# Kernel tuning notes

Hardware: AMD Instinct MI355X
Metric: run time of the kernel (lower is better)

## Reference

```python
import jax, jax.numpy as jnp
from jax import lax

D_MODEL = 1024
BATCH = 8
SEQ = 4096
DEPTH = 4

GRID_W = 64
CTX_LEN = 256
HEAD_DIM = 64
MIX_WIDTH = D_MODEL
CONV_WIDTH_A = D_MODEL // 4
RWKV_WIDTH = 3 * D_MODEL // 8
LRU_WIDTH = MIX_WIDTH - CONV_WIDTH_A - RWKV_WIDTH
RWKV_HEADS = RWKV_WIDTH // HEAD_DIM
LRU_BLOCKS = LRU_WIDTH // HEAD_DIM
W_LORA = 64
A_LORA = 64
G_LORA = 128
RWKV_COLS = 3 * RWKV_WIDTH + W_LORA + A_LORA + G_LORA
IN_COLS = 3 * CONV_WIDTH_A + RWKV_COLS + 2 * LRU_WIDTH
D_FF = 2816
LRU_C = 8.0
LRU_CONV = 4
NORM_EPS = 1e-6
GN_EPS = 64e-5


def rmsnorm(x, g):
    xf = x.astype(jnp.float32)
    y = xf * lax.rsqrt(jnp.mean(xf * xf, axis=-1, keepdims=True) + NORM_EPS)
    return (y * g.astype(jnp.float32)).astype(x.dtype)


def adaln(cvec, w, b):
    return jnp.split(jax.nn.silu(cvec) @ w + b, 9, axis=-1)


def modulate(h, shift, scale):
    return h * (1.0 + scale) + shift


def macaron_ffn(s, m, g, w_gu, w_down):
    h = modulate(rmsnorm(s, g), m[0], m[1])
    gate, up = jnp.split(h @ w_gu, 2, axis=-1)
    return s + 0.5 * m[2] * ((jax.nn.silu(gate) * up) @ w_down)


def shift_seq(u, o):
    if o == 0:
        return u
    t_len = u.shape[-2]
    pad = [(0, 0)] * u.ndim
    if o > 0:
        pad[-2] = (0, o)
        return jnp.pad(u, pad)[..., o:o + t_len, :]
    pad[-2] = (-o, 0)
    return jnp.pad(u, pad)[..., :t_len, :]


def dwconv(u, w, offsets):
    out = w[0] * shift_seq(u, offsets[0])
    for j in range(1, len(offsets)):
        out = out + w[j] * shift_seq(u, offsets[j])
    return out


def to_col_major(t, rows):
    b, s, ch = t.shape
    return t.reshape(b, rows, GRID_W, ch).transpose(0, 2, 1, 3).reshape(b, s, ch)


def from_col_major(t, rows):
    b, s, ch = t.shape
    return t.reshape(b, GRID_W, rows, ch).transpose(0, 2, 1, 3).reshape(b, s, ch)


def short_conv_mixer(p, conv_w, line_len):
    bg, cg, xin = jnp.split(p, 3, axis=-1)
    u = cg * xin
    b, t_len, ch = u.shape
    u = u.reshape(b, t_len // line_len, line_len, ch)
    y = dwconv(u, conv_w, (-1, 0, 1)).reshape(b, t_len, ch)
    return bg * y


def rwkv_scan(s0, r, w, k, v, kk, a, reverse):
    def step(s, inp):
        r_t, w_t, k_t, v_t, kk_t, a_t = inp
        sa = jnp.einsum('bhvk,bhk->bhv', s, -kk_t)
        s = (s * w_t[:, :, None, :] + sa[..., None] * (kk_t * a_t)[:, :, None, :]
             + v_t[..., None] * k_t[:, :, None, :])
        return s, jnp.einsum('bhvk,bhk->bhv', s, r_t)
    xs = tuple(jnp.moveaxis(t, 1, 0) for t in (r, w, k, v, kk, a))
    s_fin, y = lax.scan(step, s0, xs, reverse=reverse)
    return s_fin, jnp.moveaxis(y, 0, 1)


def rwkv_mixer(p, mu, w0, w2, a0, a2, g2, k_k, k_a, r_k, lnx_g, lnx_b, init):
    dt = p.dtype
    bsz, t_len, _ = p.shape
    R = RWKV_WIDTH
    p = p + mu[0] * (shift_seq(p, -1) - p) + mu[1] * (shift_seq(p, 1) - p)
    r, k, v, dw, da, dg = jnp.split(p, [R, 2 * R, 3 * R, 3 * R + W_LORA, 3 * R + W_LORA + A_LORA], axis=-1)

    def heads(t):
        return t.astype(jnp.float32).reshape(bsz, t_len, RWKV_HEADS, HEAD_DIM)

    g = jax.nn.sigmoid(dg) @ g2
    kk = heads(k * k_k)
    kk = kk * lax.rsqrt(jnp.sum(kk * kk, axis=-1, keepdims=True) + 1e-12)
    rh, vh = heads(r), heads(v)
    rk = r_k.astype(jnp.float32).reshape(RWKV_HEADS, HEAD_DIM)
    tw = jnp.tanh(dw)
    ys, bonuses, finals = [], [], []
    for d in range(2):
        w_log = -jax.nn.softplus(-(w0[d] + tw @ w2[d]).astype(jnp.float32)) - 0.5
        decay = jnp.exp(-jnp.exp(w_log))
        a = jax.nn.sigmoid(a0[d] + da @ a2[d])
        kd = heads(k * (1.0 + (a - 1.0) * k_a))
        s_fin, y = rwkv_scan(init[d], rh, heads(decay), kd, vh, kk, heads(a), reverse=(d == 1))
        ys.append(y)
        bonuses.append(jnp.sum(rh * kd * rk, axis=-1, keepdims=True) * vh)
        finals.append(s_fin)
    y_sum = ys[0] + ys[1]
    mean = jnp.mean(y_sum, axis=-1, keepdims=True)
    var = jnp.mean(jnp.square(y_sum - mean), axis=-1, keepdims=True)
    gn = ((y_sum - mean) * lax.rsqrt(var + GN_EPS)).reshape(bsz, t_len, R) * lnx_g + lnx_b
    out = (gn + (bonuses[0] + bonuses[1]).reshape(bsz, t_len, R)) * g
    return out.astype(dt), (finals[0], finals[1])


def block_diag(u, w):
    b, t_len, _ = u.shape
    ub = u.reshape(b, t_len, LRU_BLOCKS, HEAD_DIM)
    return jnp.einsum('btni,nij->btnj', ub, w).reshape(b, t_len, LRU_WIDTH)


def _lru_combine(e1, e2):
    a1, b1 = e1
    a2, b2 = e2
    return a1 * a2, a2 * b1 + b2


def rglru_mixer(p, conv_w, conv_b, w_r, b_r, w_i, b_i, lam, init):
    dt = p.dtype
    xr, gr = jnp.split(p, 2, axis=-1)
    hs, finals = [], []
    for d, offs in enumerate(((-3, -2, -1, 0), (0, 1, 2, 3))):
        u = dwconv(xr, conv_w[d], offs) + conv_b[d]
        rg = jax.nn.sigmoid(block_diag(u, w_r[d]) + b_r[d])
        ig = jax.nn.sigmoid(block_diag(u, w_i[d]) + b_i[d])
        log_a = -LRU_C * (jax.nn.softplus(-lam[d]) * rg).astype(jnp.float32)
        a = jnp.exp(log_a)
        bterm = jnp.sqrt(-jnp.expm1(2.0 * log_a)) * (ig * u).astype(jnp.float32)
        a_cum, h = lax.associative_scan(_lru_combine, (a, bterm), reverse=(d == 1), axis=1)
        h = h + a_cum * init[d][:, None, :]
        hs.append(h)
        finals.append(h[:, -1] if d == 0 else h[:, 0])
    out = jax.nn.gelu(gr) * (hs[0] + hs[1]).astype(dt)
    return out, (finals[0], finals[1])


def token_mixers(p, line_len, conv_a, rwkv_params, lru_params, rwkv_init, lru_init):
    pa, pb, pc = jnp.split(p, [3 * CONV_WIDTH_A, 3 * CONV_WIDTH_A + RWKV_COLS], axis=-1)
    ya = short_conv_mixer(pa, conv_a, line_len)
    yb, rwkv_fin = rwkv_mixer(pb, *rwkv_params, rwkv_init)
    yc, lru_fin = rglru_mixer(pc, *lru_params, lru_init)
    return jnp.concatenate([ya, yb, yc], axis=-1), rwkv_fin, lru_fin


def setup_inputs(seed: int = 0) -> dict:
    key = jax.random.key(seed)
    ks = iter(jax.random.split(key, 48))
    L, D, R, LW = DEPTH, D_MODEL, RWKV_WIDTH, LRU_WIDTH

    def nrm(shape, scale):
        return jax.random.normal(next(ks), shape, jnp.float32) * scale

    def uni(shape, lo, hi):
        return jax.random.uniform(next(ks), shape, jnp.float32, lo, hi)

    lam_a = uni((L, 2, LW), 0.9, 0.999)
    return {
        'x': nrm((BATCH, SEQ, D), 1.0),
        'c': nrm((BATCH, D), 1.0),
        'ctx': nrm((BATCH, CTX_LEN, D), 1.0),
        'c_ctx': nrm((D,), 1.0),
        'w_mod': nrm((L, D, 9 * D), 0.5 * D ** -0.5),
        'b_mod': nrm((L, 9 * D), 0.01),
        'g_ffn1': 1.0 + nrm((L, D), 0.05),
        'w_gu1': nrm((L, D, 2 * D_FF), D ** -0.5),
        'w_down1': nrm((L, D_FF, D), D_FF ** -0.5),
        'g_mix': 1.0 + nrm((L, D), 0.05),
        'w_in': nrm((L, D, IN_COLS), D ** -0.5),
        'conv_a': nrm((L, 3, CONV_WIDTH_A), 3 ** -0.5),
        'rwkv_mu': uni((L, 2, RWKV_COLS), 0.0, 0.5),
        'rwkv_w0': uni((L, 2, R), -4.0, 1.0),
        'rwkv_w2': nrm((L, 2, W_LORA, R), 0.5 * W_LORA ** -0.5),
        'rwkv_a0': nrm((L, 2, R), 0.5),
        'rwkv_a2': nrm((L, 2, A_LORA, R), 0.5 * A_LORA ** -0.5),
        'rwkv_g2': nrm((L, G_LORA, R), G_LORA ** -0.5),
        'rwkv_kk': 0.85 + nrm((L, R), 0.05),
        'rwkv_ka': 1.0 + nrm((L, R), 0.05),
        'rwkv_rk': nrm((L, R), 0.1),
        'rwkv_lnx_g': 1.0 + nrm((L, R), 0.05),
        'rwkv_lnx_b': nrm((L, R), 0.01),
        'lru_conv_w': nrm((L, 2, LRU_CONV, LW), LRU_CONV ** -0.5),
        'lru_conv_b': nrm((L, 2, LW), 0.01),
        'lru_w_r': nrm((L, 2, LRU_BLOCKS, HEAD_DIM, HEAD_DIM), HEAD_DIM ** -0.5),
        'lru_b_r': nrm((L, 2, LW), 0.01),
        'lru_w_i': nrm((L, 2, LRU_BLOCKS, HEAD_DIM, HEAD_DIM), HEAD_DIM ** -0.5),
        'lru_b_i': nrm((L, 2, LW), 0.01),
        'lru_lam': jnp.log(lam_a) - jnp.log1p(-lam_a),
        'w_out': nrm((L, MIX_WIDTH, D), MIX_WIDTH ** -0.5),
        'g_ffn2': 1.0 + nrm((L, D), 0.05),
        'w_gu2': nrm((L, D, 2 * D_FF), D ** -0.5),
        'w_down2': nrm((L, D_FF, D), D_FF ** -0.5),
        'g_final': 1.0 + nrm((D,), 0.05),
    }


def reference(x, c, ctx, c_ctx, w_mod, b_mod, g_ffn1, w_gu1, w_down1, g_mix, w_in, conv_a,
              rwkv_mu, rwkv_w0, rwkv_w2, rwkv_a0, rwkv_a2, rwkv_g2, rwkv_kk, rwkv_ka, rwkv_rk,
              rwkv_lnx_g, rwkv_lnx_b, lru_conv_w, lru_conv_b, lru_w_r, lru_b_r, lru_w_i, lru_b_i,
              lru_lam, w_out, g_ffn2, w_gu2, w_down2, g_final):
    bsz = x.shape[0]
    rows = x.shape[1] // GRID_W
    s_ctx = ctx
    for l in range(DEPTH):
        last = l == DEPTH - 1
        m_lat = [t[:, None, :] for t in adaln(c, w_mod[l], b_mod[l])]
        m_ctx = adaln(c_ctx, w_mod[l], b_mod[l])
        x = macaron_ffn(x, m_lat[0:3], g_ffn1[l], w_gu1[l], w_down1[l])
        s_ctx = macaron_ffn(s_ctx, m_ctx[0:3], g_ffn1[l], w_gu1[l], w_down1[l])
        p_ctx = modulate(rmsnorm(s_ctx, g_mix[l]), m_ctx[3], m_ctx[4]) @ w_in[l]
        p_lat = modulate(rmsnorm(x, g_mix[l]), m_lat[3], m_lat[4]) @ w_in[l]
        col_major = l % 2 == 1
        if col_major:
            p_lat = to_col_major(p_lat, rows)
        line_len = rows if col_major else GRID_W
        rwkv_p = (rwkv_mu[l], rwkv_w0[l], rwkv_w2[l], rwkv_a0[l], rwkv_a2[l], rwkv_g2[l],
                  rwkv_kk[l], rwkv_ka[l], rwkv_rk[l], rwkv_lnx_g[l], rwkv_lnx_b[l])
        lru_p = (lru_conv_w[l], lru_conv_b[l], lru_w_r[l], lru_b_r[l], lru_w_i[l], lru_b_i[l], lru_lam[l])
        rwkv_zero = jnp.zeros((bsz, RWKV_HEADS, HEAD_DIM, HEAD_DIM), jnp.float32)
        lru_zero = jnp.zeros((bsz, LRU_WIDTH), jnp.float32)
        y_ctx, rwkv_fin, lru_fin = token_mixers(p_ctx, s_ctx.shape[1], conv_a[l], rwkv_p, lru_p,
                                                (rwkv_zero, rwkv_zero), (lru_zero, lru_zero))
        y_lat, _, _ = token_mixers(p_lat, line_len, conv_a[l], rwkv_p, lru_p, rwkv_fin, lru_fin)
        if col_major:
            y_lat = from_col_major(y_lat, rows)
        x = x + m_lat[5] * (y_lat @ w_out[l])
        x = macaron_ffn(x, m_lat[6:9], g_ffn2[l], w_gu2[l], w_down2[l])
        if not last:
            s_ctx = s_ctx + m_ctx[5] * (y_ctx @ w_out[l])
            s_ctx = macaron_ffn(s_ctx, m_ctx[6:9], g_ffn2[l], w_gu2[l], w_down2[l])
    return rmsnorm(x, g_final)
```

## Files before the change

### kernel.hip

```cpp
#include <hip/hip_runtime.h>
#include <hip/hip_cooperative_groups.h>
#include <cstdio>
#include <cstdint>
namespace cg = cooperative_groups;
namespace pg8 {
#define PG8_LAS __attribute__((address_space(3)))
typedef unsigned short bf16_t;
typedef short bf16x8 __attribute__((ext_vector_type(8)));
typedef float f32x4 __attribute__((ext_vector_type(4)));
typedef unsigned u32x4 __attribute__((ext_vector_type(4)));
constexpr int BM = 256, BK = 64, HALF = 128, HTB = HALF * BK * 2  , STAGE_BYTES = 8 * HTB, NXCD = 8, WGM = 8;

__host__ __device__ __forceinline__ int lds_byte(int r, int c) { const int st = (r >> 4) * 2 + (c >> 5), rr = r & 15, cc = c & 31, ob = rr * 64 + cc * 2; return st * 1024 + (ob ^ (((ob >> 9) & 1) << 5)); }
__host__ __device__ __forceinline__ void stage_rc(int b, int& R, int& C) { const int st = b / 1024, sb = b % 1024, swz = sb ^ (((sb >> 9) & 1) << 5); R = (st >> 1) * 16 + swz / 64; C = (st & 1) * 32 + (swz % 64) / 2; }
__host__ __device__ __forceinline__ int perm32(int rho) { const int n = rho >> 4, i = rho & 15; return 8 * (i >> 2) + 4 * n + (i & 3); }

struct Unit { int pm, pn; };
struct Gemm { const bf16_t* A; const bf16_t* Bt; int M, N, K; };

struct StaticOrder {
    int nM, nN, nwg, G, c;
    __host__ __device__ void init(int M, int N, int G_, int c_) { nM = M / BM; nN = N / BM; nwg = nM * nN; G = G_; c = c_; }
    __host__ __device__ bool next(int i, Unit& u) const {
        const long L = (long)i * G + c; if (L >= nwg) return false;
// ... 160 lines not shown
enum { I_X = 0, I_C, I_CTX, I_CCTX, I_WMOD, I_BMOD, I_GFFN1, I_WGU1, I_WDOWN1, I_GMIX, I_WIN, I_CONVA, I_MU, I_W0, I_W2, I_A0, I_A2, I_G2, I_KK, I_KA, I_RK,
       I_LNG, I_LNB, I_LCW, I_LCB, I_LWR, I_LBR, I_LWI, I_LBI, I_LAM, I_WOUT, I_GFFN2, I_WGU2, I_WDOWN2, I_GFINAL, N_IN };

struct Args { const float* in[N_IN]; float* out; unsigned char* ws; int ph_lo, ph_hi; };
typedef const __attribute__((address_space(4))) Args* CArgsP;

__device__ __forceinline__ float bf2f(unsigned h) { return __builtin_bit_cast(float, h << 16); }
__device__ __forceinline__ unsigned f2bf(float f) { unsigned u = __builtin_bit_cast(unsigned, f); return (u + 0x7fffu + ((u >> 16) & 1u)) >> 16; }
__device__ __forceinline__ unsigned pk2(float lo, float hi) { unsigned r; asm("v_cvt_pk_bf16_f32 %0, %1, %2" : "=v"(r) : "v"(lo), "v"(hi)); return r; }
__device__ __forceinline__ void unpack8(v4u p, float* o) {
    o[0] = __builtin_bit_cast(float, p.x << 16); o[1] = __builtin_bit_cast(float, p.x & 0xffff0000u);
    o[2] = __builtin_bit_cast(float, p.y << 16); o[3] = __builtin_bit_cast(float, p.y & 0xffff0000u);
    o[4] = __builtin_bit_cast(float, p.z << 16); o[5] = __builtin_bit_cast(float, p.z & 0xffff0000u);
    o[6] = __builtin_bit_cast(float, p.w << 16); o[7] = __builtin_bit_cast(float, p.w & 0xffff0000u);
}
__device__ __forceinline__ v4u pack8(const float* v) { v4u o; o.x = pk2(v[0], v[1]); o.y = pk2(v[2], v[3]); o.z = pk2(v[4], v[5]); o.w = pk2(v[6], v[7]); return o; }
template <int CTRL> __device__ __forceinline__ float dppf(float v) { return __builtin_bit_cast(float, __builtin_amdgcn_update_dpp(0, __builtin_bit_cast(int, v), CTRL, 0xF, 0xF, true)); }
__device__ __forceinline__ float wave_sum(float v) {
    v += dppf<0xB1>(v); v += dppf<0x4E>(v); v += dppf<0x141>(v); v += dppf<0x140>(v);
    const float a = __builtin_bit_cast(float, __builtin_amdgcn_readlane(__builtin_bit_cast(int, v), 0)), b = __builtin_bit_cast(float, __builtin_amdgcn_readlane(__builtin_bit_cast(int, v), 16));
    const float c = __builtin_bit_cast(float, __builtin_amdgcn_readlane(__builtin_bit_cast(int, v), 32)), d = __builtin_bit_cast(float, __builtin_amdgcn_readlane(__builtin_bit_cast(int, v), 48));
    return (a + b) + (c + d);
}
__device__ __forceinline__ float sigmoidf_(float x) { return 1.0f / (1.0f + __expf(-x)); }
__device__ __forceinline__ float siluf_(float x) { return x / (1.0f + __expf(-x)); }
__device__ __forceinline__ float softplusf_(float z) { return fmaxf(z, 0.f) + log1pf(__expf(-fabsf(z))); }
__device__ __forceinline__ float tanh_fast(float x) { const float e = __expf(2.0f * fminf(fmaxf(x, -15.f), 15.f)); return 1.0f - 2.0f * __builtin_amdgcn_rcpf(e + 1.0f); }
__device__ __forceinline__ float gelu_tanh(float x) { const float u = 0.7978845608028654f * (x + 0.044715f * x * x * x); return 0.5f * x * (1.0f + tanh_fast(u)); }
__device__ __forceinline__ float reduce16(float x) { x += dppf<0xB1>(x); x += dppf<0x4E>(x); x += dppf<0x141>(x); x += dppf<0x140>(x); return x; }
__device__ __forceinline__ float reduce8(float x) { x += dppf<0xB1>(x); x += dppf<0x4E>(x); x += dppf<0x141>(x); return x; }
__device__ __forceinline__ int row_of(int b, int q, int odd) {
    if (q < CTX) return MLAT + b * CTX + q;
    const int s = q - CTX; const int t = odd ? (((s & 63) << 6) | (s >> 6)) : s;
    return b * SEQ + t;
}

struct EpiSwiGLU {
    static constexpr bool PERM = true, AFTER_DRAIN = false;
    bf16* O;
    __device__ __forceinline__ void operator()(const pg8::f32x4 (&acc)[2][2][4][2], const pg8::Unit& u, int wr, int wc, int fr, int fq) const {
        const int row0 = u.pm * 256 + wr * 64 + fr, col0 = u.pn * 128 + wc * 32 + 8 * fq;
#pragma unroll
        for (int ai = 0; ai < 2; ++ai)
#pragma unroll
            for (int m = 0; m < 4; ++m) {
                float o[8];
#pragma unroll
                for (int n = 0; n < 2; ++n)
// ... 51 lines not shown
struct EpiLora {
    static constexpr bool PERM = true, AFTER_DRAIN = false;
    const float* w0; const float* a0; const float* ka; const bf16* kt; const bf16* kk; bf16* scb; bf16* P; int odd;
    __device__ __forceinline__ void operator()(const pg8::f32x4 (&acc)[2][2][4][2], const pg8::Unit& u, int wr, int wc, int fr, int fq) const {
        asm volatile("" : "+v"(fr), "+v"(fq));
#pragma unroll
        for (int bj = 0; bj < 2; ++bj) {
            const int half = __builtin_amdgcn_readfirstlane(u.pn * 2 + bj), kind = half / 3, c = (half - kind * 3) * 128 + wc * 32 + 8 * fq;
            if (kind >= 5) continue;
#pragma unroll
            for (int ai = 0; ai < 2; ++ai)
#pragma unroll
                for (int m = 0; m < 4; ++m) {
                    const int pos = u.pm * 256 + ai * 128 + wr * 64 + m * 16 + fr;
                    float v[8];
#pragma unroll
                    for (int n = 0; n < 2; ++n)
#pragma unroll
                        for (int j = 0; j < 4; ++j) v[n * 4 + j] = acc[ai][bj][m][n][j];
                    if (kind < 2) {
                        const f32x4 q0 = *(const f32x4*)(w0 + kind * 384 + c), q1 = *(const f32x4*)(w0 + kind * 384 + c + 4);
                        const float p0[8] = {q0.x, q0.y, q0.z, q0.w, q1.x, q1.y, q1.z, q1.w};
#pragma unroll
                        for (int e = 0; e < 8; ++e) { const float wl = p0[e] + v[e]; const float sp = fmaxf(-wl, 0.f) + __logf(1.0f + __expf(-fabsf(wl)));
                            v[e] = 1.0f - __expf(-__expf(-sp - 0.5f)); }
                        *(v4u*)(scb + (size_t)(7 + kind) * SC_ELEMS + (size_t)pos * RW + c) = pack8(v);
                    } else if (kind < 4) {
                        const f32x4 q0 = *(const f32x4*)(a0 + (kind - 2) * 384 + c), q1 = *(const f32x4*)(a0 + (kind - 2) * 384 + c + 4);
                        const float p0[8] = {q0.x, q0.y, q0.z, q0.w, q1.x, q1.y, q1.z, q1.w};
#pragma unroll
                        for (int e = 0; e < 8; ++e) v[e] = sigmoidf_(p0[e] + v[e]);
                        {   float kkv[8]; unpack8(*(const v4u*)(kk + (size_t)pos * RW + c), kkv);
#pragma unroll
                            for (int e = 0; e < 8; ++e) kkv[e] *= v[e];
                            *(v4u*)(scb + (size_t)(5 + kind - 2) * SC_ELEMS + (size_t)pos * RW + c) = pack8(kkv); }
                        {   float kv[8]; unpack8(*(const v4u*)(kt + (size_t)pos * RW + c), kv);
                            const f32x4 r0 = *(const f32x4*)(ka + c), r1 = *(const f32x4*)(ka + c + 4);
                            const float p1[8] = {r0.x, r0.y, r0.z, r0.w, r1.x, r1.y, r1.z, r1.w};
#pragma unroll
                            for (int e = 0; e < 8; ++e) kv[e] *= (1.0f + (v[e] - 1.0f) * p1[e]);
                            *(v4u*)(scb + (size_t)(3 + kind - 2) * SC_ELEMS + (size_t)pos * RW + c) = pack8(kv); }
                    } else {
                        const int b = pos / QLEN, q = pos - b * QLEN;
                        *(v4u*)(P + (size_t)row_of(b, q, odd) * INCP + PC_G + c) = pack8(v);
                    }
                    asm volatile("" ::: "memory");
                }
        }
// ... 24 lines not shown
        for (int r = 0; r < 9; ++r) { acc[r][0] = 0.f; acc[r][1] = 0.f; }
#pragma unroll 8
        for (int kk = 0; kk < 128; ++kk) {
            const int k = wave * 128 + kk;
            const f32x2 w = *(const f32x2*)(Wp + (size_t)k * 9216);
#pragma unroll
            for (int r = 0; r < 9; ++r) { const float s = sl[r * 1024 + k]; acc[r][0] += s * w.x; acc[r][1] += s * w.y; }
        }
#pragma unroll
        for (int r = 0; r < 9; ++r) { part[(wave * 9 + r) * 128 + lane * 2] = acc[r][0]; part[(wave * 9 + r) * 128 + lane * 2 + 1] = acc[r][1]; }
        __syncthreads();
        for (int o = tid; o < 1152; o += NTHR) {
            const int r = o >> 7, cc = o & 127; float s = A->in[I_BMOD][l * 9216 + cgp * 128 + cc];
#pragma unroll
            for (int w8 = 0; w8 < 8; ++w8) s += part[(w8 * 9 + r) * 128 + cc];
            W.mods[(size_t)(l * 9 + r) * 9216 + cgp * 128 + cc] = s;
        }
        __syncthreads();
    }
}

__device__ __forceinline__ void transpose_item(const float* Wsrc, int K, int N, bf16* WT, int kb, int n0, int drow0, LAS float* scr, int lane) {
    const int k0 = 64 * kb;
#pragma unroll 8
    for (int i = 0; i < 32; ++i) { const int kk = 2 * i + (lane >> 5); scr[kk * 33 + (lane & 31)] = Wsrc[(size_t)(k0 + kk) * N + n0 + (lane & 31)]; }
    asm volatile("s_waitcnt lgkmcnt(0)" ::: "memory");
    const int c = lane & 7;
#pragma unroll
    for (int j = 0; j < 4; ++j) { const int n = (lane >> 3) + 8 * j; const LAS float* s = scr + (8 * c) * 33 + n;
        v4u o; o.x = pk2(s[0 * 33], s[1 * 33]); o.y = pk2(s[2 * 33], s[3 * 33]); o.z = pk2(s[4 * 33], s[5 * 33]); o.w = pk2(s[6 * 33], s[7 * 33]);
        *(v4u*)(WT + (size_t)(drow0 + n) * K + k0 + 8 * c) = o; }
    asm volatile("s_waitcnt lgkmcnt(0)" ::: "memory");
}
__device__ __forceinline__ int gu_drow(int n0) { return n0 < DFF ? 256 * (n0 >> 7) + (n0 & 127) : 256 * ((n0 - DFF) >> 7) + 128 + ((n0 - DFF) & 127); }
__device__ __forceinline__ void convert_phase(const int bx, const int G, CArgsP A, const WS& W, int l, LAS unsigned char* lds, int lane, int wave) {
    LAS float* scr = (LAS float*)(lds + wave * 16384);
    const int gw = bx * NWAVES + wave, NGW = G * NWAVES;
    constexpr int I_GU = (D / 64) * (2 * DFF / 32), I_DN = (DFF / 64) * (D / 32), I_IN = (D / 64) * (INC / 32), I_OUT = (D / 64) * (D / 32);
    constexpr int NITEMS = 2 * I_GU + 2 * I_DN + I_IN + I_OUT;
    for (int it = gw; it < NITEMS; it += NGW) {
        int r = it;
        if (r < I_GU) { const int nblk = 2 * DFF / 32, kb = r / nblk, n0 = (r % nblk) * 32; transpose_item(A->in[I_WGU1] + (size_t)l * D * 2 * DFF, D, 2 * DFF, W.wt + WT_GU1, kb, n0, gu_drow(n0), scr, lane); continue; } r -= I_GU;
        if (r < I_GU) { const int nblk = 2 * DFF / 32, kb = r / nblk, n0 = (r % nblk) * 32; transpose_item(A->in[I_WGU2] + (size_t)l * D * 2 * DFF, D, 2 * DFF, W.wt + WT_GU2, kb, n0, gu_drow(n0), scr, lane); continue; } r -= I_GU;
        if (r < I_DN) { const int nblk = D / 32, kb = r / nblk, n0 = (r % nblk) * 32; transpose_item(A->in[I_WDOWN1] + (size_t)l * DFF * D, DFF, D, W.wt + WT_DOWN1, kb, n0, n0, scr, lane); continue; } r -= I_DN;
        if (r < I_DN) { const int nblk = D / 32, kb = r / nblk, n0 = (r % nblk) * 32; transpose_item(A->in[I_WDOWN2] + (size_t)l * DFF * D, DFF, D, W.wt + WT_DOWN2, kb, n0, n0, scr, lane); continue; } r -= I_DN;
        if (r < I_IN) { const int nblk = INC / 32, kb = r / nblk, n0 = (r % nblk) * 32; transpose_item(A->in[I_WIN] + (size_t)l * D * INC, D, INC, W.wt + WT_IN, kb, n0, n0, scr, lane); continue; } r -= I_IN;
        { const int nblk = D / 32, kb = r / nblk, n0 = (r % nblk) * 32; transpose_item(A->in[I_WOUT] + (size_t)l * D * D, D, D, W.wt + WT_OUT, kb, n0, n0, scr, lane); }
    }
    for (int idx = (bx * NWAVES + wave) * 64 + lane; idx < LORA_N * LORA_K; idx += G * NTHR) {
        const int n = idx % LORA_N, k = idx / LORA_N, kind = n / 384, c = n - kind * 384;
        float v = 0.f;
        if (kind < 2) { if (k < 64) v = A->in[I_W2][((size_t)(l * 2 + kind) * 64 + k) * RW + c]; }
        else if (kind < 4) { if (k >= 64 && k < 128) v = A->in[I_A2][((size_t)(l * 2 + kind - 2) * 64 + (k - 64)) * RW + c]; }
        else if (kind == 4) { if (k >= 128) v = A->in[I_G2][((size_t)l * 128 + (k - 128)) * RW + c]; }
        W.wt[WT_LORA + (size_t)n * LORA_K + k] = (bf16)f2bf(v);
    }
}

__device__ __forceinline__ void norm_phase(const int bx, const int G, const float* lat, const float* ctxp, const float* g, const float* mods_l, int ishift, int iscale, bf16* H, int nrows, int lane, int wave) {
    const int gw = bx * NWAVES + wave, NGW = G * NWAVES;
    for (int r = gw; r < nrows; r += NGW) {
        const float* xr = r < MLAT ? lat + (size_t)r * D : ctxp + (size_t)(r - MLAT) * D;
        const int b = r < MLAT ? (r >> 12) : 8;
        const float* sh = mods_l + (size_t)b * 9216 + ishift * 1024; const float* sc = mods_l + (size_t)b * 9216 + iscale * 1024;
        f32x4 v[4]; float s = 0.f;
#pragma unroll
        for (int j = 0; j < 4; ++j) { v[j] = *(const f32x4*)(xr + (lane + 64 * j) * 4); s += (v[j].x * v[j].x + v[j].y * v[j].y) + (v[j].z * v[j].z + v[j].w * v[j].w); }
        s = wave_sum(s);
        const float rstd = rsqrtf(s * (1.0f / D) + 1e-6f);
#pragma unroll
        for (int j = 0; j < 4; ++j) {
            const int col = (lane + 64 * j) * 4;
            const f32x4 gg = *(const f32x4*)(g + col), s4 = *(const f32x4*)(sh + col), c4 = *(const f32x4*)(sc + col);
            const f32x4 h = (v[j] * rstd) * gg * (c4 + 1.0f) + s4;
            v2u o; o.x = pk2(h.x, h.y); o.y = pk2(h.z, h.w);
            *(v2u*)(H + (size_t)r * D + col) = o;
        }
    }
}
__device__ __forceinline__ void final_norm_phase(const int bx, const int G, float* xo, const float* g, int lane, int wave) {
    const int gw = bx * NWAVES + wave, NGW = G * NWAVES;
    for (int r = gw; r < MLAT; r += NGW) {
        float* xr = xo + (size_t)r * D;
        f32x4 v[4]; float s = 0.f;
#pragma unroll
        for (int j = 0; j < 4; ++j) { v[j] = *(const f32x4*)(xr + (lane + 64 * j) * 4); s += (v[j].x * v[j].x + v[j].y * v[j].y) + (v[j].z * v[j].z + v[j].w * v[j].w); }
        s = wave_sum(s);
        const float rstd = rsqrtf(s * (1.0f / D) + 1e-6f);
#pragma unroll
        for (int j = 0; j < 4; ++j) { const int col = (lane + 64 * j) * 4; const f32x4 gg = *(const f32x4*)(g + col); *(f32x4*)(xr + col) = (v[j] * rstd) * gg; }
    }
}

__device__ __forceinline__ void pre_item(int it, int& i, int& col) {
    if (it < 2304) { const int seg = it / 768, r = it - seg * 768; i = r / 48; col = seg * 384 + (r % 48) * 8; }
    else if (it < 2560) { const int r = it - 2304; i = (r & 127) >> 3; col = 1152 + (r >> 7) * 64 + (r & 7) * 8; }
    else { const int r = it - 2560; i = r >> 4; col = 1280 + (r & 15) * 8; }
}
__device__ __forceinline__ void pre_phase(const int bx, const int G, CArgsP A, const WS& W, int l, LAS unsigned char* lds, int tid, int lane, int wave) {
    LAS float* k_s = (LAS float*)lds;
    const int odd = l & 1;
    const float* mu0 = A->in[I_MU] + (size_t)l * 2 * RC; const float* mu1 = mu0 + RC;
    const float* kkp = A->in[I_KK] + l * RW;
    bf16* AP = (bf16*)((unsigned char*)W.H + HB_AP); bf16* KT = (bf16*)((unsigned char*)W.H + HB_KT);
    for (int tile = bx; tile < NB * (QLEN / 16); tile += G) {
        const int b = tile / (QLEN / 16), q0 = (tile % (QLEN / 16)) * 16;
        const int seq_lo = q0 < CTX ? 0 : CTX, seq_hi = q0 < CTX ? CTX : QLEN;
        for (int pass = 0; pass < 2; ++pass) {
            v4u rc[3], rp[3], rn[3];
#pragma unroll
            for (int u = 0; u < 3; ++u) { const int it0 = tid + NTHR * (pass * 3 + u), it = it0 < 16 * 176 ? it0 : 16 * 176 - 1;
                int i, col; pre_item(it, i, col); const int q = q0 + i;
                const int qp = q - 1 >= seq_lo ? q - 1 : q, qn = q + 1 < seq_hi ? q + 1 : q;
// ... 9 lines not shown
                    unpack8(rc[u], cur); unpack8(rp[u], prv); unpack8(rn[u], nxt);
                    const float mp = q - 1 >= seq_lo ? 1.f : 0.f, mn = q + 1 < seq_hi ? 1.f : 0.f;
#pragma unroll
                    for (int e = 0; e < 8; ++e) ps[e] = cur[e] + mu0[col + e] * (prv[e] * mp - cur[e]) + mu1[col + e] * (nxt[e] * mn - cur[e]);
                    if (col < 384) *(v4u*)(W.sc_r + pos * RW + col) = pack8(ps);
                    else if (col < 768) {
#pragma unroll
                        for (int e = 0; e < 8; ++e) k_s[i * 384 + col - 384 + e] = ps[e];
                        *(v4u*)(KT + pos * RW + (col - 384)) = pack8(ps); }
                    else if (col < 1152) *(v4u*)(W.sc_v + pos * RW + (col - 768)) = pack8(ps);
                    else if (col < 1216) {
#pragma unroll
                        for (int e = 0; e < 8; ++e) ps[e] = tanh_fast(ps[e]);
                        *(v4u*)(AP + pos * LORA_K + (col - 1152)) = pack8(ps); }
                    else if (col < 1280) *(v4u*)(AP + pos * LORA_K + 64 + (col - 1216)) = pack8(ps);
                    else {
#pragma unroll
                        for (int e = 0; e < 8; ++e) ps[e] = sigmoidf_(ps[e]);
                        *(v4u*)(AP + pos * LORA_K + 128 + (col - 1280)) = pack8(ps); }
                }
            }
        }
        __syncthreads();
        for (int it = wave; it < 96; it += NWAVES) {
            const int i = it / 6, h = it % 6, c = h * 64 + lane;
            const float val = k_s[i * 384 + c] * kkp[c];
            const float ss = wave_sum(val * val);
            W.sc_kk[((size_t)b * QLEN + q0 + i) * RW + c] = (bf16)f2bf(val * rsqrtf(ss + 1e-12f));
        }
        __syncthreads();
    }
}

__device__ __forceinline__ int q_of_step(int n, int d) { return d == 0 ? n : (n < CTX ? CTX - 1 - n : QLEN + CTX - 1 - n); }
constexpr int RCH = 32, RNCH = QLEN / RCH;
__device__ __forceinline__ void rwkv_scan_phase(const WS& W, int l, int blk, LAS unsigned char* lds, int tid, int lane, int wave) {
    const int item = blk >> 1, half = blk & 1;
    const int b = item / 12, rem = item % 12, h = rem >> 1, d = rem & 1, odd = l & 1;
    LAS float* buf = (LAS float*)lds;
    LAS float* ybuf = buf + 2 * RCH * 384;
    const bf16* s_omw = W.scb + (size_t)(7 + d) * SC_ELEMS; const bf16* s_b = W.scb + (size_t)(5 + d) * SC_ELEMS; const bf16* s_kd = W.scb + (size_t)(3 + d) * SC_ELEMS;
    const int rg = lane >> 4, j = lane & 15, rlA = (wave & 3) * 8 + rg, rlB = rlA + 4, rowA = half * 32 + rlA, rowB = half * 32 + rlB;
    v4u pre[3];
#define RW_LOAD(c) do { _Pragma("unroll") for (int jj = 0; jj < 3; ++jj) { const int p = tid + NTHR * jj, i = p / 48, r48 = p % 48, vec = r48 >> 3, part = r48 & 7; \
        const int q = q_of_step((c) * RCH + i, d); const size_t pos = (size_t)b * QLEN + q; \
        const bf16* base = vec == 0 ? s_omw : vec == 1 ? s_b : vec == 2 ? s_kd : vec == 3 ? W.sc_kk : vec == 4 ? W.sc_r : W.sc_v; \
        pre[jj] = *(const v4u*)(base + pos * RW + h * 64 + part * 8); } } while (0)
#define RW_STORE(c) do { _Pragma("unroll") for (int jj = 0; jj < 3; ++jj) { const int p = tid + NTHR * jj, i = p / 48, r48 = p % 48, vec = r48 >> 3, part = r48 & 7; \
        float f[8]; unpack8(pre[jj], f); if (vec == 0) { _Pragma("unroll") for (int e = 0; e < 8; ++e) f[e] = 1.0f - f[e]; } \
        LAS float* dst = buf + (((c) & 1) * RCH + i) * 384 + vec * 64 + part * 8; \
        *(LAS f32x4*)dst = (f32x4){f[0], f[1], f[2], f[3]}; *(LAS f32x4*)(dst + 4) = (f32x4){f[4], f[5], f[6], f[7]}; } } while (0)
// ... 108 lines not shown
            const float uv = cb[dd] + cw[dd][0] * x[t * 64 + c] + cw[dd][1] * x[(t + 1) * 64 + c] + cw[dd][2] * x[(t + 2) * 64 + c] + cw[dd][3] * x[(t + 3) * 64 + c];
            us[dd * 4096 + t * 64 + c] = uv; ub[dd * 64 * 72 + t * 72 + c] = (bf16)f2bf(uv); }
        __syncthreads();
#pragma unroll
        for (int dd = 0; dd < 2; ++dd)
#pragma unroll
            for (int rt = 0; rt < 4; ++rt) {
                pg8::f32x4 acc = {0.f, 0.f, 0.f, 0.f};
#pragma unroll
                for (int ks = 0; ks < 2; ++ks) {
                    const pg8::bf16x8 afrag = *(const LAS pg8::bf16x8*)(ub + dd * 64 * 72 + (rt * 16 + (lane & 15)) * 72 + ks * 32 + quad * 8);
                    acc = __builtin_amdgcn_mfma_f32_16x16x32_bf16(afrag, bfrag[dd][ks], acc, 0, 0, 0);
                }
#pragma unroll
                for (int jj = 0; jj < 4; ++jj) gs[((dd * 2 + g) * 64 + rt * 16 + quad * 4 + jj) * 64 + jcol] = sigmoidf_(acc[jj] + gbias[dd]);
            }
        __syncthreads();
#pragma unroll
        for (int k = 0; k < 16; ++k) { const int dd = k >> 3, t = (tid >> 6) + 8 * (k & 7);
            LAS float* ga = gs + (dd * 2) * 4096 + t * 64 + c; LAS float* gb = ga + 4096;
            const float rgv = *ga, igv = *gb, u = us[dd * 4096 + t * 64 + c];
            const float log_a = -8.0f * sp[dd] * rgv;
            const float a = __expf(log_a);
            const float bt = sqrtf(fmaxf(1.0f - a * a, 0.f)) * (igv * u);
            *ga = a; *gb = bt; }
        __syncthreads();
        if (wave < 2) {
            const int dd = wave; const int qlo = dd == 0 ? n0 : q_of_step(n0, 1) - 63;
            const LAS float* ga = gs + (dd * 2) * 4096 + lane;
#pragma unroll 8
            for (int s = 0; s < 64; ++s) { const int t = dd == 0 ? s : 63 - s;
                hstate = ga[t * 64] * hstate + ga[4096 + t * 64];
                W.H[(size_t)row_of(b, qlo + t, odd) * D + dd * LW + n * 64 + lane] = (bf16)f2bf(hstate); }
        }
        __syncthreads();
    }
#undef LRU_LOAD
}

__device__ __forceinline__ void post_phase(const int bx, const int G, CArgsP A, const WS& W, int l, LAS unsigned char* lds, int tid, int lane, int wave) {
    LAS float* hs = (LAS float*)lds;
    const int odd = l & 1;
    const float* cwa = A->in[I_CONVA] + (size_t)l * 3 * 256;
    const float* rk = A->in[I_RK] + l * RW; const float* lng = A->in[I_LNG] + l * RW; const float* lnb = A->in[I_LNB] + l * RW;
    bf16* Y = W.H;
    for (int tile = bx; tile < NB * (QLEN / 16); tile += G) {
        const int b = tile / (QLEN / 16), q0 = (tile % (QLEN / 16)) * 16;
        for (int it = tid; it < 16 * 48; it += NTHR) { const int i = it / 48, col = (it % 48) * 8; const size_t row = row_of(b, q0 + i, odd);
            float h0[8], h1[8]; unpack8(*(const v4u*)(W.H + row * D + col), h0); unpack8(*(const v4u*)(W.H + row * D + LW + col), h1);
#pragma unroll
            for (int e = 0; e < 8; ++e) hs[i * 384 + col + e] = h0[e] + h1[e]; }
        __syncthreads();
        for (int it = tid; it < 16 * 32; it += NTHR) { const int i = it >> 5, col = (it & 31) * 8, q = q0 + i;
            int lo, hi; if (q < CTX) { lo = 0; hi = CTX; } else { lo = CTX + ((q - CTX) & ~63); hi = lo + 64; }
            const size_t row = row_of(b, q, odd);
            float bg[8], cgv[8], xv[8], y[8];
            unpack8(*(const v4u*)(W.P + row * INCP + PC_BG + col), bg); unpack8(*(const v4u*)(W.P + row * INCP + PC_CG + col), cgv); unpack8(*(const v4u*)(W.P + row * INCP + PC_XIN + col), xv);
#pragma unroll
            for (int e = 0; e < 8; ++e) y[e] = cwa[256 + col + e] * (cgv[e] * xv[e]);
            if (q - 1 >= lo) { const size_t r2 = row_of(b, q - 1, odd); unpack8(*(const v4u*)(W.P + r2 * INCP + PC_CG + col), cgv); unpack8(*(const v4u*)(W.P + r2 * INCP + PC_XIN + col), xv);
#pragma unroll
                for (int e = 0; e < 8; ++e) y[e] += cwa[col + e] * (cgv[e] * xv[e]); }
            if (q + 1 < hi) { const size_t r2 = row_of(b, q + 1, odd); unpack8(*(const v4u*)(W.P + r2 * INCP + PC_CG + col), cgv); unpack8(*(const v4u*)(W.P + r2 * INCP + PC_XIN + col), xv);
#pragma unroll
                for (int e = 0; e < 8; ++e) y[e] += cwa[512 + col + e] * (cgv[e] * xv[e]); }
#pragma unroll
            for (int e = 0; e < 8; ++e) y[e] *= bg[e];
            *(v4u*)(Y + row * D + col) = pack8(y); }
        for (int k0 = 0; k0 < 12; k0 += 4) {
            float ys[4], rr[4], vv[4], kd[4], gg[4]; size_t rows[4];
#pragma unroll
            for (int u = 0; u < 4; ++u) { const int it = wave + 8 * (k0 + u), i = it / 6, h = it % 6, c = h * 64 + lane, q = q0 + i;
                const size_t row = row_of(b, q, odd), pos = (size_t)b * QLEN + q; rows[u] = row;
                ys[u] = bf2f(W.P[row * INCP + PC_Y + c]) + bf2f(W.P[row * INCP + PC_Y + RW + c]);
                rr[u] = bf2f(W.sc_r[pos * RW + c]); vv[u] = bf2f(W.sc_v[pos * RW + c]);
                kd[u] = bf2f((W.scb + (size_t)3 * SC_ELEMS)[pos * RW + c]) + bf2f((W.scb + (size_t)4 * SC_ELEMS)[pos * RW + c]);
                gg[u] = bf2f(W.P[row * INCP + PC_G + c]); }
#pragma unroll
            for (int u = 0; u < 4; ++u) { const int it = wave + 8 * (k0 + u), h = it % 6, c = h * 64 + lane;
                const float mean = wave_sum(ys[u]) * (1.0f / 64.0f); const float dv = ys[u] - mean;
                const float var = wave_sum(dv * dv) * (1.0f / 64.0f);
                const float gn = dv * rsqrtf(var + 64e-5f) * lng[c] + lnb[c];
                const float bon = wave_sum(rr[u] * kd[u] * rk[c]);
                Y[rows[u] * D + 256 + c] = (bf16)f2bf((gn + bon * vv[u]) * gg[u]); }
        }
        for (int it = tid; it < 16 * 48; it += NTHR) { const int i = it / 48, col = (it % 48) * 8; const size_t row = row_of(b, q0 + i, odd);
            float gr[8], o[8]; unpack8(*(const v4u*)(W.P + row * INCP + PC_GR + col), gr);
#pragma unroll
            for (int e = 0; e < 8; ++e) o[e] = gelu_tanh(gr[e]) * hs[i * 384 + col + e];
            *(v4u*)(Y + row * D + 640 + col) = pack8(o); }
        __syncthreads();
    }
}

#define XB_TMO      128
#define XB_XCNT(j)  (256  + 64 * (j))
#define XB_XSUB(j)  (1280 + 64 * (j))
#define XB_XGEN(j)  (2304 + 64 * (j))
#define XB_TOP      3328
#define XB_TOPGEN   3392
#define XCD_BAR_WORDS 3456
#define XB_SPIN_CAP (1u << 18)

__device__ __forceinline__ unsigned xb_ld(unsigned* p)              { return __hip_atomic_load(p, __ATOMIC_RELAXED, __HIP_MEMORY_SCOPE_AGENT); }
__device__ __forceinline__ unsigned xb_add(unsigned* p, unsigned v) { return __hip_atomic_fetch_add(p, v, __ATOMIC_RELAXED, __HIP_MEMORY_SCOPE_AGENT); }
__device__ __forceinline__ unsigned xb_xcc_id() { return (unsigned)__builtin_amdgcn_s_getreg((3 << 11) | 20) & 0xFu; }
#define XB_SPIN(cond, bar) do { unsigned _sp = 0; while (cond) { __builtin_amdgcn_s_sleep(1); \
    if ((++_sp & 255u) == 0u) { if (xb_ld(&(bar)[XB_TMO])) break; if (_sp > XB_SPIN_CAP) { atomicAdd(&(bar)[XB_TMO], 1u); break; } } } } while (0)

struct XcdBarrier {
    unsigned* bar; unsigned x;
    volatile LAS unsigned* st;
};
// ... 149 lines not shown
```

Baseline: 11.83 ms.

## Vectorize mixer epilogues, simplify decay math, and batch rows in norm phases

Replaces the softplus/exp-exp decay formula with an algebraically equivalent exp(-e^-0.5 * sigmoid) form. It swaps divisions and sqrt for fast hardware reciprocal and sqrt intrinsics. The RWKV group-norm, kk normalization and LRU conv epilogues now process 8 contiguous bf16 values per lane with reduce8 instead of full-wave reductions on scalar loads. The norm phases handle two rows per iteration, the weight transpose loads into registers before writing to LDS, and the gelu input loads are issued early. The goal is fewer transcendental operations, less scalar memory traffic and more memory-level parallelism, at the cost of higher register pressure and slight numeric differences.

```diff
diff --git a/kernel.hip b/kernel.hip
--- a/kernel.hip
+++ b/kernel.hip
@@ -206,8 +206,8 @@
     const float c = __builtin_bit_cast(float, __builtin_amdgcn_readlane(__builtin_bit_cast(int, v), 32)), d = __builtin_bit_cast(float, __builtin_amdgcn_readlane(__builtin_bit_cast(int, v), 48));
     return (a + b) + (c + d);
 }
-__device__ __forceinline__ float sigmoidf_(float x) { return 1.0f / (1.0f + __expf(-x)); }
-__device__ __forceinline__ float siluf_(float x) { return x / (1.0f + __expf(-x)); }
+__device__ __forceinline__ float sigmoidf_(float x) { return __builtin_amdgcn_rcpf(1.0f + __expf(-x)); }
+__device__ __forceinline__ float siluf_(float x) { return x * __builtin_amdgcn_rcpf(1.0f + __expf(-x)); }
 __device__ __forceinline__ float softplusf_(float z) { return fmaxf(z, 0.f) + log1pf(__expf(-fabsf(z))); }
 __device__ __forceinline__ float tanh_fast(float x) { const float e = __expf(2.0f * fminf(fmaxf(x, -15.f), 15.f)); return 1.0f - 2.0f * __builtin_amdgcn_rcpf(e + 1.0f); }
 __device__ __forceinline__ float gelu_tanh(float x) { const float u = 0.7978845608028654f * (x + 0.044715f * x * x * x); return 0.5f * x * (1.0f + tanh_fast(u)); }
@@ -305,8 +305,8 @@
                         const f32x4 q0 = *(const f32x4*)(w0 + kind * 384 + c), q1 = *(const f32x4*)(w0 + kind * 384 + c + 4);
                         const float p0[8] = {q0.x, q0.y, q0.z, q0.w, q1.x, q1.y, q1.z, q1.w};
 #pragma unroll
-                        for (int e = 0; e < 8; ++e) { const float wl = p0[e] + v[e]; const float sp = fmaxf(-wl, 0.f) + __logf(1.0f + __expf(-fabsf(wl)));
-                            v[e] = 1.0f - __expf(-__expf(-sp - 0.5f)); }
+                        for (int e = 0; e < 8; ++e) { const float wl = p0[e] + v[e];
+                            v[e] = 1.0f - __expf(-0.6065306597126334f * sigmoidf_(wl)); }
                         *(v4u*)(scb + (size_t)(7 + kind) * SC_ELEMS + (size_t)pos * RW + c) = pack8(v);
                     } else if (kind < 4) {
                         const f32x4 q0 = *(const f32x4*)(a0 + (kind - 2) * 384 + c), q1 = *(const f32x4*)(a0 + (kind - 2) * 384 + c + 4);
@@ -377,8 +377,11 @@
 
 __device__ __forceinline__ void transpose_item(const float* Wsrc, int K, int N, bf16* WT, int kb, int n0, int drow0, LAS float* scr, int lane) {
     const int k0 = 64 * kb;
-#pragma unroll 8
-    for (int i = 0; i < 32; ++i) { const int kk = 2 * i + (lane >> 5); scr[kk * 33 + (lane & 31)] = Wsrc[(size_t)(k0 + kk) * N + n0 + (lane & 31)]; }
+    float tv[32];
+#pragma unroll
+    for (int i = 0; i < 32; ++i) tv[i] = Wsrc[(size_t)(k0 + 2 * i + (lane >> 5)) * N + n0 + (lane & 31)];
+#pragma unroll
+    for (int i = 0; i < 32; ++i) scr[(2 * i + (lane >> 5)) * 33 + (lane & 31)] = tv[i];
     asm volatile("s_waitcnt lgkmcnt(0)" ::: "memory");
     const int c = lane & 7;
 #pragma unroll
@@ -414,36 +417,46 @@
 
 __device__ __forceinline__ void norm_phase(const int bx, const int G, const float* lat, const float* ctxp, const float* g, const float* mods_l, int ishift, int iscale, bf16* H, int nrows, int lane, int wave) {
     const int gw = bx * NWAVES + wave, NGW = G * NWAVES;
-    for (int r = gw; r < nrows; r += NGW) {
-        const float* xr = r < MLAT ? lat + (size_t)r * D : ctxp + (size_t)(r - MLAT) * D;
-        const int b = r < MLAT ? (r >> 12) : 8;
-        const float* sh = mods_l + (size_t)b * 9216 + ishift * 1024; const float* sc = mods_l + (size_t)b * 9216 + iscale * 1024;
-        f32x4 v[4]; float s = 0.f;
-#pragma unroll
-        for (int j = 0; j < 4; ++j) { v[j] = *(const f32x4*)(xr + (lane + 64 * j) * 4); s += (v[j].x * v[j].x + v[j].y * v[j].y) + (v[j].z * v[j].z + v[j].w * v[j].w); }
-        s = wave_sum(s);
-        const float rstd = rsqrtf(s * (1.0f / D) + 1e-6f);
+    for (int r0 = gw; r0 < nrows; r0 += 2 * NGW) {
+        const int r1 = r0 + NGW < nrows ? r0 + NGW : r0;
+        const float* xa = r0 < MLAT ? lat + (size_t)r0 * D : ctxp + (size_t)(r0 - MLAT) * D;
+        const float* xb = r1 < MLAT ? lat + (size_t)r1 * D : ctxp + (size_t)(r1 - MLAT) * D;
+        f32x4 va[4], vb[4]; float sa = 0.f, sb = 0.f;
+#pragma unroll
+        for (int j = 0; j < 4; ++j) { va[j] = *(const f32x4*)(xa + (lane + 64 * j) * 4); vb[j] = *(const f32x4*)(xb + (lane + 64 * j) * 4); }
+#pragma unroll
+        for (int j = 0; j < 4; ++j) { sa += (va[j].x * va[j].x + va[j].y * va[j].y) + (va[j].z * va[j].z + va[j].w * va[j].w); sb += (vb[j].x * vb[j].x + vb[j].y * vb[j].y) + (vb[j].z * vb[j].z + vb[j].w * vb[j].w); }
+        sa = wave_sum(sa); sb = wave_sum(sb);
+        const float rsa = rsqrtf(sa * (1.0f / D) + 1e-6f), rsb = rsqrtf(sb * (1.0f / D) + 1e-6f);
+        const int ba = r0 < MLAT ? (r0 >> 12) : 8, bb = r1 < MLAT ? (r1 >> 12) : 8;
+        const float* sha = mods_l + (size_t)ba * 9216 + ishift * 1024; const float* sca = mods_l + (size_t)ba * 9216 + iscale * 1024;
+        const float* shb = mods_l + (size_t)bb * 9216 + ishift * 1024; const float* scb2 = mods_l + (size_t)bb * 9216 + iscale * 1024;
 #pragma unroll
         for (int j = 0; j < 4; ++j) {
             const int col = (lane + 64 * j) * 4;
-            const f32x4 gg = *(const f32x4*)(g + col), s4 = *(const f32x4*)(sh + col), c4 = *(const f32x4*)(sc + col);
-            const f32x4 h = (v[j] * rstd) * gg * (c4 + 1.0f) + s4;
-            v2u o; o.x = pk2(h.x, h.y); o.y = pk2(h.z, h.w);
-            *(v2u*)(H + (size_t)r * D + col) = o;
+            const f32x4 gg = *(const f32x4*)(g + col);
+            { const f32x4 s4 = *(const f32x4*)(sha + col), c4 = *(const f32x4*)(sca + col); const f32x4 h = (va[j] * rsa) * gg * (c4 + 1.0f) + s4;
+              v2u o; o.x = pk2(h.x, h.y); o.y = pk2(h.z, h.w); *(v2u*)(H + (size_t)r0 * D + col) = o; }
+            if (r1 != r0) { const f32x4 s4 = *(const f32x4*)(shb + col), c4 = *(const f32x4*)(scb2 + col); const f32x4 h = (vb[j] * rsb) * gg * (c4 + 1.0f) + s4;
+              v2u o; o.x = pk2(h.x, h.y); o.y = pk2(h.z, h.w); *(v2u*)(H + (size_t)r1 * D + col) = o; }
         }
     }
 }
 __device__ __forceinline__ void final_norm_phase(const int bx, const int G, float* xo, const float* g, int lane, int wave) {
     const int gw = bx * NWAVES + wave, NGW = G * NWAVES;
-    for (int r = gw; r < MLAT; r += NGW) {
-        float* xr = xo + (size_t)r * D;
-        f32x4 v[4]; float s = 0.f;
-#pragma unroll
-        for (int j = 0; j < 4; ++j) { v[j] = *(const f32x4*)(xr + (lane + 64 * j) * 4); s += (v[j].x * v[j].x + v[j].y * v[j].y) + (v[j].z * v[j].z + v[j].w * v[j].w); }
-        s = wave_sum(s);
-        const float rstd = rsqrtf(s * (1.0f / D) + 1e-6f);
-#pragma unroll
-        for (int j = 0; j < 4; ++j) { const int col = (lane + 64 * j) * 4; const f32x4 gg = *(const f32x4*)(g + col); *(f32x4*)(xr + col) = (v[j] * rstd) * gg; }
+    for (int r0 = gw; r0 < MLAT; r0 += 2 * NGW) {
+        const int r1 = r0 + NGW < MLAT ? r0 + NGW : r0;
+        float* xa = xo + (size_t)r0 * D; float* xb = xo + (size_t)r1 * D;
+        f32x4 va[4], vb[4]; float sa = 0.f, sb = 0.f;
+#pragma unroll
+        for (int j = 0; j < 4; ++j) { va[j] = *(const f32x4*)(xa + (lane + 64 * j) * 4); vb[j] = *(const f32x4*)(xb + (lane + 64 * j) * 4); }
+#pragma unroll
+        for (int j = 0; j < 4; ++j) { sa += (va[j].x * va[j].x + va[j].y * va[j].y) + (va[j].z * va[j].z + va[j].w * va[j].w); sb += (vb[j].x * vb[j].x + vb[j].y * vb[j].y) + (vb[j].z * vb[j].z + vb[j].w * vb[j].w); }
+        sa = wave_sum(sa); sb = wave_sum(sb);
+        const float rsa = rsqrtf(sa * (1.0f / D) + 1e-6f), rsb = rsqrtf(sb * (1.0f / D) + 1e-6f);
+#pragma unroll
+        for (int j = 0; j < 4; ++j) { const int col = (lane + 64 * j) * 4; const f32x4 gg = *(const f32x4*)(g + col);
+            *(f32x4*)(xa + col) = (va[j] * rsa) * gg; if (r1 != r0) *(f32x4*)(xb + col) = (vb[j] * rsb) * gg; }
     }
 }
 
@@ -499,11 +512,15 @@
             }
         }
         __syncthreads();
-        for (int it = wave; it < 96; it += NWAVES) {
-            const int i = it / 6, h = it % 6, c = h * 64 + lane;
-            const float val = k_s[i * 384 + c] * kkp[c];
-            const float ss = wave_sum(val * val);
-            W.sc_kk[((size_t)b * QLEN + q0 + i) * RW + c] = (bf16)f2bf(val * rsqrtf(ss + 1e-12f));
+        for (int it = wave * 8 + (lane >> 3); it < 96; it += 64) {
+            const int i = it / 6, h = it % 6, c = h * 64 + (lane & 7) * 8;
+            float kv[8]; float ss = 0.f;
+#pragma unroll
+            for (int e = 0; e < 8; ++e) { kv[e] = k_s[i * 384 + c + e] * kkp[c + e]; ss += kv[e] * kv[e]; }
+            const float rn = rsqrtf(reduce8(ss) + 1e-12f);
+#pragma unroll
+            for (int e = 0; e < 8; ++e) kv[e] *= rn;
+            *(v4u*)(W.sc_kk + ((size_t)b * QLEN + q0 + i) * RW + c) = pack8(kv);
         }
         __syncthreads();
     }
@@ -658,7 +675,7 @@
             const float rgv = *ga, igv = *gb, u = us[dd * 4096 + t * 64 + c];
             const float log_a = -8.0f * sp[dd] * rgv;
             const float a = __expf(log_a);
-            const float bt = sqrtf(fmaxf(1.0f - a * a, 0.f)) * (igv * u);
+            const float bt = __builtin_amdgcn_sqrtf(fmaxf(1.0f - a * a, 0.f)) * (igv * u);
             *ga = a; *gb = bt; }
         __syncthreads();
         if (wave < 2) {
@@ -687,44 +704,49 @@
 #pragma unroll
             for (int e = 0; e < 8; ++e) hs[i * 384 + col + e] = h0[e] + h1[e]; }
         __syncthreads();
-        for (int it = tid; it < 16 * 32; it += NTHR) { const int i = it >> 5, col = (it & 31) * 8, q = q0 + i;
+        v4u grv[2];
+#pragma unroll
+        for (int u = 0; u < 2; ++u) { const int it0 = tid + NTHR * u, it = it0 < 16 * 48 ? it0 : 16 * 48 - 1; const int i = it / 48, col = (it % 48) * 8;
+            grv[u] = *(const v4u*)(W.P + (size_t)row_of(b, q0 + i, odd) * INCP + PC_GR + col); }
+        {   const int it = tid, i = it >> 5, col = (it & 31) * 8, q = q0 + i;
             int lo, hi; if (q < CTX) { lo = 0; hi = CTX; } else { lo = CTX + ((q - CTX) & ~63); hi = lo + 64; }
-            const size_t row = row_of(b, q, odd);
-            float bg[8], cgv[8], xv[8], y[8];
-            unpack8(*(const v4u*)(W.P + row * INCP + PC_BG + col), bg); unpack8(*(const v4u*)(W.P + row * INCP + PC_CG + col), cgv); unpack8(*(const v4u*)(W.P + row * INCP + PC_XIN + col), xv);
-#pragma unroll
-            for (int e = 0; e < 8; ++e) y[e] = cwa[256 + col + e] * (cgv[e] * xv[e]);
-            if (q - 1 >= lo) { const size_t r2 = row_of(b, q - 1, odd); unpack8(*(const v4u*)(W.P + r2 * INCP + PC_CG + col), cgv); unpack8(*(const v4u*)(W.P + r2 * INCP + PC_XIN + col), xv);
-#pragma unroll
-                for (int e = 0; e < 8; ++e) y[e] += cwa[col + e] * (cgv[e] * xv[e]); }
-            if (q + 1 < hi) { const size_t r2 = row_of(b, q + 1, odd); unpack8(*(const v4u*)(W.P + r2 * INCP + PC_CG + col), cgv); unpack8(*(const v4u*)(W.P + r2 * INCP + PC_XIN + col), xv);
-#pragma unroll
-                for (int e = 0; e < 8; ++e) y[e] += cwa[512 + col + e] * (cgv[e] * xv[e]); }
-#pragma unroll
-            for (int e = 0; e < 8; ++e) y[e] *= bg[e];
+            const size_t row = row_of(b, q, odd), rp = row_of(b, q - 1 >= lo ? q - 1 : q, odd), rn = row_of(b, q + 1 < hi ? q + 1 : q, odd);
+            const float mp = q - 1 >= lo ? 1.f : 0.f, mn = q + 1 < hi ? 1.f : 0.f;
+            const v4u l0 = *(const v4u*)(W.P + row * INCP + PC_BG + col), l1 = *(const v4u*)(W.P + row * INCP + PC_CG + col), l2 = *(const v4u*)(W.P + row * INCP + PC_XIN + col);
+            const v4u l3 = *(const v4u*)(W.P + rp * INCP + PC_CG + col), l4 = *(const v4u*)(W.P + rp * INCP + PC_XIN + col);
+            const v4u l5 = *(const v4u*)(W.P + rn * INCP + PC_CG + col), l6 = *(const v4u*)(W.P + rn * INCP + PC_XIN + col);
+            float bg[8], c0[8], x0[8], c1[8], x1[8], c2[8], x2[8], y[8];
+            unpack8(l0, bg); unpack8(l1, c0); unpack8(l2, x0); unpack8(l3, c1); unpack8(l4, x1); unpack8(l5, c2); unpack8(l6, x2);
+#pragma unroll
+            for (int e = 0; e < 8; ++e) y[e] = bg[e] * (cwa[256 + col + e] * (c0[e] * x0[e]) + mp * cwa[col + e] * (c1[e] * x1[e]) + mn * cwa[512 + col + e] * (c2[e] * x2[e]));
             *(v4u*)(Y + row * D + col) = pack8(y); }
-        for (int k0 = 0; k0 < 12; k0 += 4) {
-            float ys[4], rr[4], vv[4], kd[4], gg[4]; size_t rows[4];
-#pragma unroll
-            for (int u = 0; u < 4; ++u) { const int it = wave + 8 * (k0 + u), i = it / 6, h = it % 6, c = h * 64 + lane, q = q0 + i;
-                const size_t row = row_of(b, q, odd), pos = (size_t)b * QLEN + q; rows[u] = row;
-                ys[u] = bf2f(W.P[row * INCP + PC_Y + c]) + bf2f(W.P[row * INCP + PC_Y + RW + c]);
-                rr[u] = bf2f(W.sc_r[pos * RW + c]); vv[u] = bf2f(W.sc_v[pos * RW + c]);
-                kd[u] = bf2f((W.scb + (size_t)3 * SC_ELEMS)[pos * RW + c]) + bf2f((W.scb + (size_t)4 * SC_ELEMS)[pos * RW + c]);
-                gg[u] = bf2f(W.P[row * INCP + PC_G + c]); }
-#pragma unroll
-            for (int u = 0; u < 4; ++u) { const int it = wave + 8 * (k0 + u), h = it % 6, c = h * 64 + lane;
-                const float mean = wave_sum(ys[u]) * (1.0f / 64.0f); const float dv = ys[u] - mean;
-                const float var = wave_sum(dv * dv) * (1.0f / 64.0f);
-                const float gn = dv * rsqrtf(var + 64e-5f) * lng[c] + lnb[c];
-                const float bon = wave_sum(rr[u] * kd[u] * rk[c]);
-                Y[rows[u] * D + 256 + c] = (bf16)f2bf((gn + bon * vv[u]) * gg[u]); }
-        }
-        for (int it = tid; it < 16 * 48; it += NTHR) { const int i = it / 48, col = (it % 48) * 8; const size_t row = row_of(b, q0 + i, odd);
-            float gr[8], o[8]; unpack8(*(const v4u*)(W.P + row * INCP + PC_GR + col), gr);
-#pragma unroll
-            for (int e = 0; e < 8; ++e) o[e] = gelu_tanh(gr[e]) * hs[i * 384 + col + e];
-            *(v4u*)(Y + row * D + 640 + col) = pack8(o); }
+        for (int it = wave * 8 + (lane >> 3); it < 96; it += 64) {
+            const int i = it / 6, h = it % 6, c = h * 64 + (lane & 7) * 8, q = q0 + i;
+            const size_t row = row_of(b, q, odd), pos = (size_t)b * QLEN + q;
+            float y0[8], y1[8], rr[8], vv[8], k0[8], k1[8], gg[8];
+            unpack8(*(const v4u*)(W.P + row * INCP + PC_Y + c), y0); unpack8(*(const v4u*)(W.P + row * INCP + PC_Y + RW + c), y1);
+            unpack8(*(const v4u*)(W.sc_r + pos * RW + c), rr); unpack8(*(const v4u*)(W.sc_v + pos * RW + c), vv);
+            unpack8(*(const v4u*)(W.scb + (size_t)3 * SC_ELEMS + pos * RW + c), k0); unpack8(*(const v4u*)(W.scb + (size_t)4 * SC_ELEMS + pos * RW + c), k1);
+            unpack8(*(const v4u*)(W.P + row * INCP + PC_G + c), gg);
+            float sum = 0.f, bon = 0.f;
+#pragma unroll
+            for (int e = 0; e < 8; ++e) { y0[e] += y1[e]; sum += y0[e]; bon += rr[e] * (k0[e] + k1[e]) * rk[c + e]; }
+            const float mean = reduce8(sum) * (1.0f / 64.0f); bon = reduce8(bon);
+            float sq = 0.f;
+#pragma unroll
+            for (int e = 0; e < 8; ++e) { y0[e] -= mean; sq += y0[e] * y0[e]; }
+            const float rstd = rsqrtf(reduce8(sq) * (1.0f / 64.0f) + 64e-5f);
+#pragma unroll
+            for (int e = 0; e < 8; ++e) y0[e] = (y0[e] * rstd * lng[c + e] + lnb[c + e] + bon * vv[e]) * gg[e];
+            *(v4u*)(Y + row * D + 256 + c) = pack8(y0);
+        }
+#pragma unroll
+        for (int u = 0; u < 2; ++u) { const int it = tid + NTHR * u;
+            if (it < 16 * 48) { const int i = it / 48, col = (it % 48) * 8; const size_t row = row_of(b, q0 + i, odd);
+                float gr[8], o[8]; unpack8(grv[u], gr);
+#pragma unroll
+                for (int e = 0; e < 8; ++e) o[e] = gelu_tanh(gr[e]) * hs[i * 384 + col + e];
+                *(v4u*)(Y + row * D + 640 + col) = pack8(o); } }
         __syncthreads();
     }
 }
```

Result: faster. 11.02 ms (-6.9%).
